# Performance work log

Hardware: AMD Instinct MI355X
Metric: run time of the kernel (lower is better)

Reference implementation:

```python
"""One inference step of a two-layer hybrid chunk-causal streaming encoder.

Layer i uses token mixer (i mod 2): layer 0 is a multi-scale causal pooling mixer
(PoolFormer style) and layer 1 is DSA-style sparse attention (lightning indexer with top-k
key selection, then gathered GQA softmax attention with rotary). Every layer is followed by a
squared-ReLU MLP. Pre-RMSNorm before each sub-layer, plain residual adds, one final RMSNorm.

Inputs:
  x_prompt   (BATCH, SEQ, D_MODEL)         first SEQ frames of BATCH new streams (pos 0..SEQ-1)
  x_sample   (DEC_BATCH, DEC_SEQ, D_MODEL) next frames of DEC_BATCH running streams
                                           (pos PAST_LEN..PAST_LEN+DEC_SEQ-1)
  state_pool (N_POOL_LAYERS, DEC_BATCH, POOL_STATE, D_MODEL)  last 15 normalised mixer-input rows
  cache_k    (N_ATTN_LAYERS, DEC_BATCH, PAST_LEN, N_KV_HEADS, HEAD_DIM)  rotary-applied keys
  cache_v    (N_ATTN_LAYERS, DEC_BATCH, PAST_LEN, N_KV_HEADS, HEAD_DIM)  values
  cache_kidx (N_ATTN_LAYERS, DEC_BATCH, PAST_LEN, IDX_DIM)               rotary-applied indexer keys
  weights (see setup_inputs).

Returns the tuple
  (y_prompt        (BATCH, SEQ, D_MODEL),
   y_sample        (DEC_BATCH, DEC_SEQ, D_MODEL),
   new_pool_prompt (N_POOL_LAYERS, BATCH, POOL_STATE, D_MODEL),
   new_pool_sample (N_POOL_LAYERS, DEC_BATCH, POOL_STATE, D_MODEL),
   new_k_prompt    (N_ATTN_LAYERS, BATCH, SEQ, N_KV_HEADS, HEAD_DIM),
   new_v_prompt    (N_ATTN_LAYERS, BATCH, SEQ, N_KV_HEADS, HEAD_DIM),
   new_kidx_prompt (N_ATTN_LAYERS, BATCH, SEQ, IDX_DIM),
   new_k_sample    (N_ATTN_LAYERS, DEC_BATCH, DEC_SEQ, N_KV_HEADS, HEAD_DIM),
   new_v_sample    (N_ATTN_LAYERS, DEC_BATCH, DEC_SEQ, N_KV_HEADS, HEAD_DIM),
   new_kidx_sample (N_ATTN_LAYERS, DEC_BATCH, DEC_SEQ, IDX_DIM))
"""
import jax, jax.numpy as jnp
from jax import lax

D_MODEL = 1024
BATCH = 32
SEQ = 2048
DEPTH = 2
DEC_BATCH = 16
DEC_SEQ = 64
PAST_LEN = 2048

CHUNK = 64
N_MIXERS = 2
N_POOL_LAYERS = (DEPTH + 1) // 2
N_ATTN_LAYERS = DEPTH // 2
POOL_WINDOWS = (2, 4, 8, 16)
N_POOL_GROUPS = 4
POOL_GROUP = D_MODEL // N_POOL_GROUPS
POOL_STATE = max(POOL_WINDOWS) - 1
N_HEADS = 16
HEAD_DIM = D_MODEL // N_HEADS
N_KV_HEADS = 4
KV_GROUP = N_HEADS // N_KV_HEADS
N_IDX_HEADS = 8
IDX_DIM = 64
TOPK_MAX = 256
Q_BLOCK = 128
ROPE_THETA = 10000.0
D_FF = 4 * D_MODEL
EPS = 1e-6
NEG = -1e30
Q_W = N_HEADS * HEAD_DIM
KV_W = N_KV_HEADS * HEAD_DIM
QI_W = N_IDX_HEADS * IDX_DIM
PROJ_W = Q_W + 2 * KV_W + QI_W + IDX_DIM + N_IDX_HEADS


def _rmsnorm(x, g):
    xf = x.astype(jnp.float32)
    xf = xf * lax.rsqrt(jnp.mean(xf * xf, axis=-1, keepdims=True) + EPS)
    return (xf * g.astype(jnp.float32)).astype(x.dtype)


def _rope(x, pos):
    d = x.shape[-1]
    inv_freq = 1.0 / (ROPE_THETA ** (jnp.arange(0, d, 2, dtype=jnp.float32) / d))
    ang = pos.astype(jnp.float32)[:, None] * inv_freq[None, :]
    c = jnp.cos(ang)[None, :, None, :]
    s = jnp.sin(ang)[None, :, None, :]
    xf = x.astype(jnp.float32)
    x1, x2 = xf[..., : d // 2], xf[..., d // 2:]
    return jnp.concatenate([x1 * c - x2 * s, x2 * c + x1 * s], axis=-1).astype(x.dtype)


def _pool_mixer(h, pos, past, w, scale):
    B, T, D = h.shape
    if past is None:
        past = jnp.zeros((B, POOL_STATE, D), h.dtype)
    padded = jnp.concatenate([past.astype(h.dtype), h], axis=1)
    cs = jnp.cumsum(padded.astype(jnp.float32), axis=1)
    cs0 = jnp.concatenate([jnp.zeros((B, 1, D), jnp.float32), cs], axis=1)
    P = POOL_STATE
    hf = h.astype(jnp.float32)
    outs = []
    for g, win in enumerate(POOL_WINDOWS):
        sl = slice(g * POOL_GROUP, (g + 1) * POOL_GROUP)
        wsum = cs0[:, P + 1: P + 1 + T, sl] - cs0[:, P + 1 - win: P + 1 - win + T, sl]
        cnt = jnp.minimum(pos + 1, win).astype(jnp.float32)[None, :, None]
        diff = (wsum / cnt - hf[..., sl]).astype(h.dtype)
        outs.append(diff @ w[g])
    y = jnp.concatenate(outs, axis=-1) * scale
    return y, padded[:, -POOL_STATE:]


def _dsa_attend(q, qi, wi, qpos, k, v, kidx, kpos, n_sel):
    B, T = q.shape[0], q.shape[1]
    logits = jnp.einsum('bthd,bsd->bths', qi.astype(jnp.float32), kidx.astype(jnp.float32)) * (IDX_DIM ** -0.5)
    score = jnp.einsum('bths,bth->bts', jax.nn.relu(logits), wi.astype(jnp.float32))
    qchunk = qpos // CHUNK
    adm = (kpos[None, :] // CHUNK) <= qchunk[:, None]
    score = jnp.where(adm[None], score, NEG)
    _, idx = lax.top_k(score, n_sel)
    valid = (kpos[idx] // CHUNK) <= qchunk[None, :, None]
    gather = jax.vmap(lambda a, i: a[i])
    kg = gather(k, idx)
    vg = gather(v, idx)
    qg = q.reshape(B, T, N_KV_HEADS, KV_GROUP, HEAD_DIM)
    s = jnp.einsum('btgrd,btkgd->btgrk', qg, kg).astype(jnp.float32) * (HEAD_DIM ** -0.5)
    s = jnp.where(valid[:, :, None, None, :], s, NEG)
    p = jax.nn.softmax(s, axis=-1).astype(v.dtype)
    o = jnp.einsum('btgrk,btkgd->btgrd', p, vg)
    return o.reshape(B, T, N_HEADS * HEAD_DIM)


def _attn_mixer(h, pos, past, w_in, w_o):
    B, T, _ = h.shape
    p = h @ w_in
    o0 = 0
    q = p[..., o0:o0 + Q_W].reshape(B, T, N_HEADS, HEAD_DIM); o0 += Q_W
    k = p[..., o0:o0 + KV_W].reshape(B, T, N_KV_HEADS, HEAD_DIM); o0 += KV_W
    v = p[..., o0:o0 + KV_W].reshape(B, T, N_KV_HEADS, HEAD_DIM); o0 += KV_W
    qi = p[..., o0:o0 + QI_W].reshape(B, T, N_IDX_HEADS, IDX_DIM); o0 += QI_W
    ki = p[..., o0:o0 + IDX_DIM].reshape(B, T, 1, IDX_DIM); o0 += IDX_DIM
    wi = p[..., o0:o0 + N_IDX_HEADS] * (N_IDX_HEADS ** -0.5)
    q = _rope(q, pos)
    k = _rope(k, pos)
    qi = _rope(qi, pos)
    ki = _rope(ki, pos)[:, :, 0]
    if past is None:
        k_all, v_all, ki_all = k, v, ki
    else:
        kc, vc, kic = past
        k_all = jnp.concatenate([kc, k.astype(kc.dtype)], axis=1)
        v_all = jnp.concatenate([vc, v.astype(vc.dtype)], axis=1)
        ki_all = jnp.concatenate([kic, ki.astype(kic.dtype)], axis=1)
    L = k_all.shape[1]
    kpos = jnp.arange(L, dtype=jnp.int32)
    n_sel = min(TOPK_MAX, L // 4)
    if T % Q_BLOCK == 0:
        nb = T // Q_BLOCK
        to_blocks = lambda a: jnp.moveaxis(a.reshape(B, nb, Q_BLOCK, *a.shape[2:]), 1, 0)
        xs = (to_blocks(q), to_blocks(qi), to_blocks(wi), pos.reshape(nb, Q_BLOCK))
        ob = lax.map(lambda a: _dsa_attend(a[0], a[1], a[2], a[3], k_all, v_all, ki_all, kpos, n_sel), xs)
        o = jnp.moveaxis(ob, 0, 1).reshape(B, T, N_HEADS * HEAD_DIM)
    else:
        o = _dsa_attend(q, qi, wi, pos, k_all, v_all, ki_all, kpos, n_sel)
    return o @ w_o, (k, v, ki)


def _mlp(h, w_up, w_down):
    u = jax.nn.relu(h @ w_up)
    return (u * u) @ w_down


def _trunk(x, pos, pool_past, attn_past, norm_mix, norm_mlp, norm_final, pool_w, pool_scale,
           attn_w_in, attn_w_o, mlp_w_up, mlp_w_down):
    pool_new, k_new, v_new, ki_new = [], [], [], []
    for i in range(DEPTH):
        h = _rmsnorm(x, norm_mix[i])
        j = i // N_MIXERS
        if i % N_MIXERS == 0:
            past = None if pool_past is None else pool_past[j]
            y, st = _pool_mixer(h, pos, past, pool_w[j], pool_scale[j])
            pool_new.append(st)
        else:
            past = None if attn_past is None else (attn_past[0][j], attn_past[1][j], attn_past[2][j])
            y, (kn, vn, kin) = _attn_mixer(h, pos, past, attn_w_in[j], attn_w_o[j])
            k_new.append(kn); v_new.append(vn); ki_new.append(kin)
        x = x + y.astype(x.dtype)
        x = x + _mlp(_rmsnorm(x, norm_mlp[i]), mlp_w_up[i], mlp_w_down[i]).astype(x.dtype)
    return (_rmsnorm(x, norm_final), jnp.stack(pool_new), jnp.stack(k_new), jnp.stack(v_new), jnp.stack(ki_new))


def setup_inputs(seed: int = 0) -> dict:
    key = jax.random.key(seed)
    ks = jax.random.split(key, 16)
    f32 = jnp.float32
    nrm = lambda k, shape, s: jax.random.normal(k, shape, f32) * s
    return {
        "x_prompt": nrm(ks[0], (BATCH, SEQ, D_MODEL), 1.0),
        "x_sample": nrm(ks[1], (DEC_BATCH, DEC_SEQ, D_MODEL), 1.0),
        "state_pool": nrm(ks[2], (N_POOL_LAYERS, DEC_BATCH, POOL_STATE, D_MODEL), 1.0),
        "cache_k": nrm(ks[3], (N_ATTN_LAYERS, DEC_BATCH, PAST_LEN, N_KV_HEADS, HEAD_DIM), 1.0),
        "cache_v": nrm(ks[4], (N_ATTN_LAYERS, DEC_BATCH, PAST_LEN, N_KV_HEADS, HEAD_DIM), 1.0),
        "cache_kidx": nrm(ks[5], (N_ATTN_LAYERS, DEC_BATCH, PAST_LEN, IDX_DIM), 1.0),
        "norm_mix": 1.0 + nrm(ks[6], (DEPTH, D_MODEL), 0.02),
        "norm_mlp": 1.0 + nrm(ks[7], (DEPTH, D_MODEL), 0.02),
        "norm_final": 1.0 + nrm(ks[8], (D_MODEL,), 0.02),
        "pool_w": nrm(ks[9], (N_POOL_LAYERS, N_POOL_GROUPS, POOL_GROUP, POOL_GROUP), POOL_GROUP ** -0.5),
        "pool_scale": 1.0 + nrm(ks[10], (N_POOL_LAYERS, D_MODEL), 0.02),
        "attn_w_in": nrm(ks[11], (N_ATTN_LAYERS, D_MODEL, PROJ_W), D_MODEL ** -0.5),
        "attn_w_o": nrm(ks[12], (N_ATTN_LAYERS, Q_W, D_MODEL), Q_W ** -0.5),
        "mlp_w_up": nrm(ks[13], (DEPTH, D_MODEL, D_FF), D_MODEL ** -0.5),
        "mlp_w_down": nrm(ks[14], (DEPTH, D_FF, D_MODEL), D_FF ** -0.5),
    }


def reference(x_prompt, x_sample, state_pool, cache_k, cache_v, cache_kidx, norm_mix, norm_mlp, norm_final,
              pool_w, pool_scale, attn_w_in, attn_w_o, mlp_w_up, mlp_w_down):
    T_p = x_prompt.shape[1]
    T_s = x_sample.shape[1]
    past_len = cache_k.shape[2]
    pos_p = jnp.arange(T_p, dtype=jnp.int32)
    pos_s = past_len + jnp.arange(T_s, dtype=jnp.int32)
    y_prompt, pool_p, k_p, v_p, ki_p = _trunk(
        x_prompt, pos_p, None, None, norm_mix, norm_mlp, norm_final, pool_w, pool_scale,
        attn_w_in, attn_w_o, mlp_w_up, mlp_w_down)
    y_sample, pool_s, k_s, v_s, ki_s = _trunk(
        x_sample, pos_s, state_pool, (cache_k, cache_v, cache_kidx), norm_mix, norm_mlp, norm_final,
        pool_w, pool_scale, attn_w_in, attn_w_o, mlp_w_up, mlp_w_down)
    return (y_prompt, y_sample, pool_p, pool_s, k_p, v_p, ki_p, k_s, v_s, ki_s)
```

## Files before the change

### kernel.hip

```cpp
#include <hip/hip_runtime.h>
#include <hip/hip_cooperative_groups.h>
#include <cstdio>
#include <cstdint>
namespace cg = cooperative_groups;

#define LAS __attribute__((address_space(3)))
#define DI __device__ __forceinline__
typedef unsigned short bf16_t;
typedef short bf16x8 __attribute__((ext_vector_type(8)));
typedef float f32x2 __attribute__((ext_vector_type(2)));
typedef float f32x4 __attribute__((ext_vector_type(4)));
typedef float f32x16 __attribute__((ext_vector_type(16)));
typedef unsigned u32x2 __attribute__((ext_vector_type(2)));
typedef unsigned u32x4 __attribute__((ext_vector_type(4)));
typedef __bf16 bfv2 __attribute__((ext_vector_type(2)));

constexpr int D = 1024, NP = 65536, NS = 1024, NR = NP + NS, TP = 2048, TS = 64, LS = 2112, DFF = 4096;
constexpr int NWIN = 2304;
constexpr int MASKW = 68;
constexpr float EPS = 1e-6f;
constexpr size_t O_Y = 0, O_POOLP = 68157440, O_POOLS = 68648960, O_KP = 68894720, O_VP = 85671936, O_KIP = 102449152,
                 O_KS = 106643456, O_VS = 106905600, O_KIS = 107167744;
constexpr size_t WS_WPOOL = 0;
constexpr size_t WS_WIN = WS_WPOOL + 524288;
// ... 75 lines not shown
    const size_t tstepA = 2 * hstepA, tstepB = 2 * hstepB;
    const unsigned ldsw = (unsigned)wid * 1024u;
    const int aoff = lds_byte(wr * 64 + fr, fq * 8), boff = lds_byte(wc * 32 + fr, fq * 8);
#define PG8_SA(b, h) (((b) * 2 + (h)) * HTB)
#define PG8_SB(b, h) ((4 + (b) * 2 + (h)) * HTB)
#define PG8_STAGE(bufoff, gbase, voff) do { _Pragma("unroll") for (int _i = 0; _i < 2; ++_i) \
        __builtin_amdgcn_global_load_lds((const unsigned*)((const char*)(gbase) + (voff)[_i]), (LAS unsigned*)(lds + (bufoff) + ldsw + _i * 8192), 16, 0, 0); } while (0)
#define PG8_LDA(dst, b, h) do { _Pragma("unroll") for (int m = 0; m < 4; ++m) _Pragma("unroll") for (int k = 0; k < 2; ++k) dst[m][k] = *(const LAS bf16x8*)(lds + PG8_SA(b, h) + aoff + m * 2048 + k * 1024); } while (0)
#define PG8_LDB(dst, b, h) do { _Pragma("unroll") for (int n = 0; n < 2; ++n) _Pragma("unroll") for (int k = 0; k < 2; ++k) dst[n][k] = *(const LAS bf16x8*)(lds + PG8_SB(b, h) + boff + n * 2048 + k * 1024); } while (0)
#define PG8_MMA(ai, bj, At, Bt) do { __builtin_amdgcn_s_setprio(1); _Pragma("unroll") for (int m = 0; m < 4; ++m) _Pragma("unroll") for (int n = 0; n < 2; ++n) _Pragma("unroll") for (int k = 0; k < 2; ++k) \
        acc[ai][bj][m][n] = __builtin_amdgcn_mfma_f32_16x16x32_bf16(Bt[n][k], At[m][k], acc[ai][bj][m][n], 0, 0, 0); __builtin_amdgcn_s_setprio(0); } while (0)
#define PG8_WAIT_V(n) asm volatile("s_waitcnt vmcnt(" #n ")" ::: "memory")
#define PG8_WAIT_L(n) asm volatile("s_waitcnt lgkmcnt(" #n ")" ::: "memory")
#define PG8_BAR __builtin_amdgcn_s_barrier()
#define PG8_SCHED __builtin_amdgcn_sched_barrier(0)
    Unit cur, nxt; int ui = 0;
    if (!S.next(0, cur)) return;
    f32x4 acc[2][2][4][2];
#pragma unroll
    for (int a = 0; a < 2; ++a)
#pragma unroll
        for (int b = 0; b < 2; ++b)
#pragma unroll
            for (int m = 0; m < 4; ++m)
#pragma unroll
                for (int n = 0; n < 2; ++n) acc[a][b][m][n] = (f32x4){0.f, 0.f, 0.f, 0.f};
    bf16x8 At[4][2], B0[2][2], B1[2][2];
    const char* cA = (const char*)g.A + (size_t)cur.pm * tstepA + (size_t)cur.pn * g.a_pn_bytes; const char* cB = (const char*)g.Bt + (size_t)cur.pn * tstepB;
    PG8_STAGE(PG8_SB(0, 0), cB, voffB); PG8_STAGE(PG8_SB(0, 1), cB + hstepB, voffB); PG8_STAGE(PG8_SA(0, 0), cA, voffA); PG8_STAGE(PG8_SA(0, 1), cA + hstepA, voffA);
    if (wr == 1) PG8_BAR;
    PG8_WAIT_V(2); PG8_BAR;
    PG8_STAGE(PG8_SB(1, 0), cB + kstep, voffB); PG8_STAGE(PG8_SA(1, 0), cA + kstep, voffA); PG8_STAGE(PG8_SB(1, 1), cB + hstepB + kstep, voffB);
    PG8_WAIT_V(6); PG8_BAR;
    for (;;) {
        const bool has_next = S.next(ui + 1, nxt);
        const char* nA = has_next ? (const char*)g.A + (size_t)nxt.pm * tstepA + (size_t)nxt.pn * g.a_pn_bytes : cA; const char* nB = has_next ? (const char*)g.Bt + (size_t)nxt.pn * tstepB : cB;
#pragma unroll 1
        for (int t = 0; t < nt; t += 2) {
            const bool last = (t == nt - 2);
            const char* a1 = cA + (size_t)(t + 1) * kstep;
            const char* a2 = last ? nA : cA + (size_t)(t + 2) * kstep; const char* b2 = last ? nB : cB + (size_t)(t + 2) * kstep;
            const char* a3 = a2 + kstep; const char* b3 = b2 + kstep;
            PG8_LDB(B0, 0, 0); PG8_LDB(B1, 0, 1); PG8_SCHED; PG8_LDA(At, 0, 0); PG8_STAGE(PG8_SA(1, 1), a1 + hstepA, voffA);
            PG8_WAIT_V(8); PG8_WAIT_L(0); PG8_BAR; PG8_MMA(0, 0, At, B0); PG8_MMA(0, 1, At, B1); PG8_BAR; PG8_SCHED;
            PG8_LDA(At, 0, 1); PG8_STAGE(PG8_SB(0, 0), b2, voffB); PG8_STAGE(PG8_SB(0, 1), b2 + hstepB, voffB); PG8_STAGE(PG8_SA(0, 0), a2, voffA);
            PG8_WAIT_V(8); PG8_WAIT_L(0); PG8_BAR; PG8_MMA(1, 0, At, B0); PG8_MMA(1, 1, At, B1); PG8_BAR; PG8_SCHED;
            PG8_LDB(B0, 1, 0); PG8_LDB(B1, 1, 1); PG8_SCHED; PG8_LDA(At, 1, 0); PG8_STAGE(PG8_SA(0, 1), a2 + hstepA, voffA);
            PG8_WAIT_V(8); PG8_WAIT_L(0); PG8_BAR; PG8_MMA(0, 0, At, B0); PG8_MMA(0, 1, At, B1); PG8_BAR; PG8_SCHED;
            PG8_LDA(At, 1, 1); PG8_STAGE(PG8_SB(1, 0), b3, voffB); PG8_STAGE(PG8_SB(1, 1), b3 + hstepB, voffB); PG8_STAGE(PG8_SA(1, 0), a3, voffA);
            PG8_WAIT_V(8); PG8_WAIT_L(0); PG8_BAR; PG8_MMA(1, 0, At, B0); PG8_MMA(1, 1, At, B1); PG8_BAR; PG8_SCHED;
        }
        if (wr == 0) PG8_BAR;
        E(acc, cur, wr, wc, fr, fq);
        if (!has_next) break;
#pragma unroll
        for (int a = 0; a < 2; ++a)
#pragma unroll
            for (int b = 0; b < 2; ++b)
#pragma unroll
                for (int m = 0; m < 4; ++m)
#pragma unroll
                    for (int n = 0; n < 2; ++n) acc[a][b][m][n] = (f32x4){0.f, 0.f, 0.f, 0.f};
        cur = nxt; cA = nA; cB = nB; ++ui;
        if (wr == 1) PG8_BAR;
    }
    PG8_WAIT_V(0);
    PG8_BAR;
#undef PG8_SA
#undef PG8_SB
#undef PG8_STAGE
#undef PG8_LDA
#undef PG8_LDB
#undef PG8_MMA
#undef PG8_WAIT_V
#undef PG8_WAIT_L
#undef PG8_BAR
#undef PG8_SCHED
}
}
using pg8::Unit;

DI float row_rstd(const float* ss, int row) {
    const f32x4* p = (const f32x4*)(ss + (size_t)row * 16);
    f32x4 a = p[0], b = p[1], c = p[2], d = p[3];
    const float s = ((a.x + a.y) + (a.z + a.w)) + ((b.x + b.y) + (b.z + b.w)) + ((c.x + c.y) + (c.z + c.w)) + ((d.x + d.y) + (d.z + d.w));
    return __builtin_amdgcn_rsqf(s * (1.0f / 1024.0f) + EPS);
}

template <bool HAS_SCALE, bool IN_F32>
struct EpiRes {
    const float* xin_p; const float* xin_s; bf16_t* X; const float* colscale; float* ss;
    DI void operator()(const f32x4 (&acc)[2][2][4][2], const Unit& u, int wr, int wc, int fr, int fq) const {
        const int col0 = u.pn * 256 + wc * 32 + 8 * fq;
        float sq[2][4];
#pragma unroll
        for (int ai = 0; ai < 2; ++ai)
#pragma unroll
            for (int m = 0; m < 4; ++m) sq[ai][m] = 0.f;
#pragma unroll
        for (int bj = 0; bj < 2; ++bj) {
            const int col = col0 + bj * 128;
            f32x4 sc0, sc1;
            if (HAS_SCALE) { sc0 = *(const f32x4*)(colscale + col); sc1 = *(const f32x4*)(colscale + col + 4); }
#pragma unroll
            for (int ai = 0; ai < 2; ++ai)
#pragma unroll
                for (int m = 0; m < 4; ++m) {
                    const int row = u.pm * 256 + ai * 128 + wr * 64 + m * 16 + fr;
                    bf16_t* xb = X + (size_t)row * D + col;
                    f32x4 x0, x1;
                    if (IN_F32) {
                        const float* xr = (row < NP) ? xin_p + (size_t)row * D : xin_s + (size_t)(row - NP) * D;
                        x0 = *(const f32x4*)(xr + col); x1 = *(const f32x4*)(xr + col + 4);
                    } else {
                        const u32x4 h = *(const u32x4*)xb;
                        x0 = (f32x4){__uint_as_float(h.x << 16), __uint_as_float(h.x & 0xffff0000u), __uint_as_float(h.y << 16), __uint_as_float(h.y & 0xffff0000u)};
                        x1 = (f32x4){__uint_as_float(h.z << 16), __uint_as_float(h.z & 0xffff0000u), __uint_as_float(h.w << 16), __uint_as_float(h.w & 0xffff0000u)};
                    }
                    f32x4 y0 = acc[ai][bj][m][0], y1 = acc[ai][bj][m][1];
                    if (HAS_SCALE) { y0 = y0 * sc0; y1 = y1 * sc1; }
                    x0 = x0 + y0; x1 = x1 + y1;
                    sq[ai][m] += (x0.x * x0.x + x0.y * x0.y) + (x0.z * x0.z + x0.w * x0.w) + (x1.x * x1.x + x1.y * x1.y) + (x1.z * x1.z + x1.w * x1.w);
                    u32x4 o; o.x = pk2(x0.x, x0.y); o.y = pk2(x0.z, x0.w); o.z = pk2(x1.x, x1.y); o.w = pk2(x1.z, x1.w);
                    *(u32x4*)xb = o;
                }
        }
#pragma unroll
        for (int ai = 0; ai < 2; ++ai)
#pragma unroll
            for (int m = 0; m < 4; ++m) {
                const int row = u.pm * 256 + ai * 128 + wr * 64 + m * 16 + fr;
                float q = sq[ai][m];
                q += __shfl_xor(q, 16); q += __shfl_xor(q, 32);
                if (fq == 0) ss[(size_t)row * 16 + u.pn * 4 + wc] = q;
            }
    }
};

struct EpiUp {
    const float* ss; bf16_t* U;
    DI void operator()(const f32x4 (&acc)[2][2][4][2], const Unit& u, int wr, int wc, int fr, int fq) const {
        const int col0 = u.pn * 256 + wc * 32 + 8 * fq;
#pragma unroll
        for (int ai = 0; ai < 2; ++ai)
#pragma unroll
            for (int m = 0; m < 4; ++m) {
                const int row = u.pm * 256 + ai * 128 + wr * 64 + m * 16 + fr;
                const float rstd = row_rstd(ss, row);
#pragma unroll
                for (int bj = 0; bj < 2; ++bj) {
                    f32x4 v0 = acc[ai][bj][m][0] * rstd, v1 = acc[ai][bj][m][1] * rstd;
                    float e[8] = {v0.x, v0.y, v0.z, v0.w, v1.x, v1.y, v1.z, v1.w};
#pragma unroll
                    for (int i = 0; i < 8; ++i) { const float r = fmaxf(e[i], 0.f); e[i] = r * r; }
                    u32x4 o; o.x = pk2(e[0], e[1]); o.y = pk2(e[2], e[3]); o.z = pk2(e[4], e[5]); o.w = pk2(e[6], e[7]);
                    *(u32x4*)(U + (size_t)row * DFF + col0 + bj * 128) = o;
                }
            }
    }
};

struct EpiWin {
    const float* ss; const float* rope;
    bf16_t *Q, *QI, *KP, *VTP, *KIP, *KS, *VTS, *KIS; float* WI; float* out;
    DI void operator()(const f32x4 (&acc)[2][2][4][2], const Unit& u, int wr, int wc, int fr, int fq) const {
        const int q8 = (wc & 1) * 4 + fq;
        const bool smp = u.pm >= 256;
#pragma unroll
        for (int ai = 0; ai < 2; ++ai)
#pragma unroll
            for (int m = 0; m < 4; ++m) {
                const int row = u.pm * 256 + ai * 128 + wr * 64 + m * 16 + fr;
                const float rstd = row_rstd(ss, row);
                int b, pos, L; size_t rl;
                if (smp) { const int rs = row - NP; b = rs >> 6; pos = 2048 + (rs & 63); L = LS; rl = rs; } else { b = row >> 11; pos = row & 2047; L = 2048; rl = row; }
                const f32x4 cs0 = *(const f32x4*)(rope + ((size_t)pos * 32 + 4 * q8) * 2), cs1 = *(const f32x4*)(rope + ((size_t)pos * 32 + 4 * q8) * 2 + 4);
                const float cc[4] = {cs0.x, cs0.z, cs1.x, cs1.z}, sn[4] = {cs0.y, cs0.w, cs1.y, cs1.w};
#pragma unroll
                for (int bj = 0; bj < 2; ++bj) {
                    const int blk = u.pn * 4 + bj * 2 + (wc >> 1);
                    const f32x4 v0 = acc[ai][bj][m][0] * rstd, v1 = acc[ai][bj][m][1] * rstd;
                    const float a0[4] = {v0.x, v0.y, v0.z, v0.w}, a1[4] = {v1.x, v1.y, v1.z, v1.w};
                    float r1[4], r2[4];
#pragma unroll
                    for (int i = 0; i < 4; ++i) { r1[i] = a0[i] * cc[i] - a1[i] * sn[i]; r2[i] = a1[i] * cc[i] + a0[i] * sn[i]; }
                    if (blk < 16) {
                        bf16_t* p = Q + (size_t)row * 1024 + blk * 64 + 4 * q8;
                        u32x2 lo = {pk2(r1[0] * 0.125f, r1[1] * 0.125f), pk2(r1[2] * 0.125f, r1[3] * 0.125f)}, hi = {pk2(r2[0] * 0.125f, r2[1] * 0.125f), pk2(r2[2] * 0.125f, r2[3] * 0.125f)};
                        *(u32x2*)p = lo; *(u32x2*)(p + 32) = hi;
                    } else if (blk < 20) {
                        const int g = blk - 16;
                        float* po = out + (smp ? O_KS : O_KP) + rl * 256 + g * 64 + 4 * q8;
                        *(f32x4*)po = (f32x4){r1[0], r1[1], r1[2], r1[3]}; *(f32x4*)(po + 32) = (f32x4){r2[0], r2[1], r2[2], r2[3]};
                        bf16_t* p = (smp ? KS : KP) + (((size_t)b * 4 + g) * L + pos) * 64 + 4 * q8;
                        u32x2 lo = {pk2(r1[0], r1[1]), pk2(r1[2], r1[3])}, hi = {pk2(r2[0], r2[1]), pk2(r2[2], r2[3])};
                        *(u32x2*)p = lo; *(u32x2*)(p + 32) = hi;
                    } else if (blk < 24) {
                        const int g = blk - 20;
                        float* po = out + (smp ? O_VS : O_VP) + rl * 256 + g * 64 + 8 * q8;
                        *(f32x4*)po = v0; *(f32x4*)(po + 4) = v1;
                        bf16_t* p = (smp ? VTS : VTP) + (((size_t)b * 4 + g) * 64 + 8 * q8) * L + pos;
                        const unsigned w0 = pk2(a0[0], a0[1]), w1 = pk2(a0[2], a0[3]), w2 = pk2(a1[0], a1[1]), w3 = pk2(a1[2], a1[3]);
                        p[0] = (bf16_t)w0; p[(size_t)L] = (bf16_t)(w0 >> 16); p[(size_t)2 * L] = (bf16_t)w1; p[(size_t)3 * L] = (bf16_t)(w1 >> 16);
                        p[(size_t)4 * L] = (bf16_t)w2; p[(size_t)5 * L] = (bf16_t)(w2 >> 16); p[(size_t)6 * L] = (bf16_t)w3; p[(size_t)7 * L] = (bf16_t)(w3 >> 16);
                    } else if (blk < 32) {
                        bf16_t* p = QI + (size_t)row * 512 + (blk - 24) * 64 + 4 * q8;
                        u32x2 lo = {pk2(r1[0] * 0.125f, r1[1] * 0.125f), pk2(r1[2] * 0.125f, r1[3] * 0.125f)}, hi = {pk2(r2[0] * 0.125f, r2[1] * 0.125f), pk2(r2[2] * 0.125f, r2[3] * 0.125f)};
                        *(u32x2*)p = lo; *(u32x2*)(p + 32) = hi;
                    } else if (blk == 32) {
                        float* po = out + (smp ? O_KIS : O_KIP) + rl * 64 + 4 * q8;
                        *(f32x4*)po = (f32x4){r1[0], r1[1], r1[2], r1[3]}; *(f32x4*)(po + 32) = (f32x4){r2[0], r2[1], r2[2], r2[3]};
                        bf16_t* p = (smp ? KIS : KIP) + ((size_t)b * L + pos) * 64 + 4 * q8;
                        u32x2 lo = {pk2(r1[0], r1[1]), pk2(r1[2], r1[3])}, hi = {pk2(r2[0], r2[1]), pk2(r2[2], r2[3])};
                        *(u32x2*)p = lo; *(u32x2*)(p + 32) = hi;
                    } else if (blk == 33 && q8 == 0) {
                        const float s = 0.35355339059327373f;
                        float* p = WI + (size_t)row * 8;
                        *(f32x4*)p = v0 * s; *(f32x4*)(p + 4) = v1 * s;
                    }
                }
            }
    }
};

DI int win_rowmap(int n) {
    const bool roped = (n < 1280) || (n >= 1536 && n < 2112);
    if (!roped) return n;
    const int j = n & 63, base = n & ~63;
    return base + (j < 32 ? 8 * (j >> 2) + (j & 3) : 8 * ((j - 32) >> 2) + 4 + (j & 3));
}
template <bool WINMAP>
DI void transpose_item(const float* W, int K, int N, bf16_t* WT, LAS float* scr, int item, int lane, const float* gk = nullptr) {
    const int nblk = (N + 31) / 32, kb = item / nblk, nb = item % nblk, k0 = 64 * kb, n0 = 32 * nb;
    const int ncol = n0 + (lane & 31);
#pragma unroll 8
    for (int i = 0; i < 32; ++i) { const int kk = 2 * i + (lane >> 5); float v = (ncol < N) ? W[(size_t)(k0 + kk) * N + ncol] : 0.f; if (gk) v *= gk[k0 + kk]; scr[kk * 33 + (lane & 31)] = v; }
    asm volatile("s_waitcnt lgkmcnt(0)" ::: "memory");
    const int c = lane & 7;
#pragma unroll
    for (int j = 0; j < 4; ++j) {
        const int nl = (lane >> 3) + 8 * j, n = n0 + nl;
        const LAS float* s = scr + (8 * c) * 33 + nl;
        u32x4 o; o.x = pk2(s[0], s[33]); o.y = pk2(s[2 * 33], s[3 * 33]); o.z = pk2(s[4 * 33], s[5 * 33]); o.w = pk2(s[6 * 33], s[7 * 33]);
        if (n < N) { const int rowo = WINMAP ? win_rowmap(n) : n; *(u32x4*)(WT + (size_t)rowo * K + k0 + 8 * c) = o; }
    }
    asm volatile("s_waitcnt lgkmcnt(0)" ::: "memory");
}

DI void phase0(const Args& a, LAS unsigned char* lds, int part, int vb, int VG) {
    const int tid = threadIdx.x, wave = tid >> 6, lane = tid & 63, G = VG;
    LAS float* scr = (LAS float*)(lds + wave * 8448);
    unsigned char* ws = a.ws;
    const int gw = vb * 8 + wave, NGW = G * 8;
    const bool pa = part & 1, pb = part & 2, pc = part & 4;
    constexpr int I_POOL = 4 * 4 * 8, I_WIN = 16 * 67, I_WO = 16 * 32, I_UP = 16 * 128, I_DN = 64 * 32;
    constexpr int NITEMS = I_POOL + I_WIN + I_WO + 2 * I_UP + 2 * I_DN;
    for (int it = gw; it < NITEMS; it += NGW) {
        int r = it;
        if (r < I_POOL) { if (!pa) continue; const int g = r >> 5; transpose_item<false>(a.in[9] + (size_t)g * 65536, 256, 256, (bf16_t*)(ws + WS_WPOOL) + (size_t)g * 65536, scr, r & 31, lane); continue; } r -= I_POOL;
        if (r < I_WIN) { if (!pb) continue; transpose_item<true>(a.in[11], 1024, 2120, (bf16_t*)(ws + WS_WIN), scr, r, lane, a.in[6] + D); continue; } r -= I_WIN;
        if (r < I_WO) { if (!pb) continue; transpose_item<false>(a.in[12], 1024, 1024, (bf16_t*)(ws + WS_WO), scr, r, lane); continue; } r -= I_WO;
        if (r < 2 * I_UP) { const int l = r / I_UP; if (!(l ? pb : pc)) continue; transpose_item<false>(a.in[13] + (size_t)l * 4194304, 1024, 4096, (bf16_t*)(ws + (l ? WS_WUP1 : WS_WUP0)), scr, r % I_UP, lane, a.in[7] + (size_t)l * D); continue; } r -= 2 * I_UP;
        { const int l = r / I_DN; if (!(l ? pb : pc)) continue; transpose_item<false>(a.in[14] + (size_t)l * 4194304, 4096, 1024, (bf16_t*)(ws + (l ? WS_WDN1 : WS_WDN0)), scr, r % I_DN, lane); }
    }
    if (!pb) return;
    const int gt = vb * 512 + tid, NGT = G * 512;
    { u32x4* z = (u32x4*)((bf16_t*)(ws + WS_WIN) + (size_t)2120 * 1024); const int n16 = (NWIN - 2120) * 1024 * 2 / 16;
      for (int i = gt; i < n16; i += NGT) z[i] = (u32x4){0u, 0u, 0u, 0u}; }
    { float* rt = (float*)(ws + WS_ROPE);
      for (int i = gt; i < LS * 32; i += NGT) {
          const int pos = i >> 5, f = i & 31;
          double inv = 1.0; for (int k = 0; k < f; ++k) inv *= 0.7498942093324559;
          double rev = (double)pos * inv * 0.15915494309189535; rev -= __builtin_rint(rev);
          const float fr = (float)rev;
          rt[2 * i] = __builtin_amdgcn_cosf(fr); rt[2 * i + 1] = __builtin_amdgcn_sinf(fr);
      } }
    { const float* src = a.in[5]; bf16_t* dst = (bf16_t*)(ws + WS_KIS);
      for (int i = gt; i < 16 * 2048 * 8; i += NGT) {
          const int b = i >> 14, s = (i >> 3) & 2047, d8 = i & 7;
          const f32x4 v0 = *(const f32x4*)(src + (size_t)i * 8), v1 = *(const f32x4*)(src + (size_t)i * 8 + 4);
          u32x4 o = {pk2(v0.x, v0.y), pk2(v0.z, v0.w), pk2(v1.x, v1.y), pk2(v1.z, v1.w)};
          *(u32x4*)(dst + ((size_t)b * LS + s) * 64 + d8 * 8) = o;
      } }
    { const float* src = a.in[3]; bf16_t* dst = (bf16_t*)(ws + WS_KS);
      for (int i = gt; i < 16 * 2048 * 4 * 8; i += NGT) {
          const int d8 = i & 7, g = (i >> 3) & 3, s = (i >> 5) & 2047, b = i >> 16;
          const f32x4 v0 = *(const f32x4*)(src + (size_t)i * 8), v1 = *(const f32x4*)(src + (size_t)i * 8 + 4);
          u32x4 o = {pk2(v0.x, v0.y), pk2(v0.z, v0.w), pk2(v1.x, v1.y), pk2(v1.z, v1.w)};
          *(u32x4*)(dst + (((size_t)b * 4 + g) * LS + s) * 64 + d8 * 8) = o;
      } }
    { const float* src = a.in[4]; bf16_t* dst = (bf16_t*)(ws + WS_VTS);
      for (int i = gt; i < 16 * 4 * 256 * 64; i += NGT) {
          const int d = i & 63, s8 = (i >> 6) & 255, g = (i >> 14) & 3, b = i >> 16;
          const float* p = src + (((size_t)b * 2048 + s8 * 8) * 4 + g) * 64 + d;
          float v[8];
#pragma unroll
          for (int j = 0; j < 8; ++j) v[j] = p[(size_t)j * 256];
          u32x4 o = {pk2(v[0], v[1]), pk2(v[2], v[3]), pk2(v[4], v[5]), pk2(v[6], v[7])};
          *(u32x4*)(dst + (((size_t)b * 4 + g) * 64 + d) * LS + s8 * 8) = o;
      } }
}

DI void phase1(const Args& a, LAS unsigned char* lds) {
    const int tid = threadIdx.x, half = tid >> 8, ht = tid & 255, wv = ht >> 6, lane = tid & 63, G = gridDim.x;
    LAS float* rs = (LAS float*)(lds) + half * 64;
    const float* gmix = a.in[6];
    bf16_t* Dout = (bf16_t*)(a.ws + WS_HA);
    const int c = 4 * ht;
    const f32x4 gq = *(const f32x4*)(gmix + c);
    const int win = 2 << wv;
    for (int base = blockIdx.x * 2; base < 2080; base += 2 * G) {
        const int it = base + half;
        const bool smp = it >= 2048;
        int b, t0, T; const float* xs; size_t rowbase;
        if (smp) { b = (it - 2048) >> 1; t0 = ((it - 2048) & 1) * 32; T = TS; xs = a.in[1] + (size_t)b * TS * D; rowbase = (size_t)NP + b * TS; }
        else { b = it >> 6; t0 = (it & 63) * 32; T = TP; xs = a.in[0] + (size_t)b * TP * D; rowbase = (size_t)b * TP; }
        const float* past = a.in[2] + (size_t)b * 15 * D;
        __syncthreads();
        for (int i = wv; i < 47; i += 4) {
            const int t = t0 + i - 15;
            if (t >= 0) {
                const f32x4* xr = (const f32x4*)(xs + (size_t)t * D) + lane;
                float s = 0.f;
#pragma unroll
                for (int j = 0; j < 4; ++j) { const f32x4 v = xr[64 * j]; s += (v.x * v.x + v.y * v.y) + (v.z * v.z + v.w * v.w); }
#pragma unroll
                for (int o = 1; o < 64; o <<= 1) s += __shfl_xor(s, o);
                if (lane == 0) rs[i] = __builtin_amdgcn_rsqf(s * (1.0f / 1024.0f) + EPS);
            }
        }
        __syncthreads();
        auto hrow = [&](int r) -> f32x4 {
            const int t = t0 + r;
            if (t < 0) { if (smp) return *(const f32x4*)(past + (size_t)(15 + t) * D + c); return (f32x4){0.f, 0.f, 0.f, 0.f}; }
            const f32x4 v = *(const f32x4*)(xs + (size_t)t * D + c);
            return v * rs[r + 15] * gq;
        };
        f32x4 S = {0.f, 0.f, 0.f, 0.f};
        for (int j = 1; j < win; ++j) S = S + hrow(-j);
        float* pout = a.out + (smp ? O_POOLS : O_POOLP) + (size_t)b * 15 * D + c;
#pragma unroll 4
        for (int r = 0; r < 32; ++r) {
            const f32x4 hv = hrow(r);
            S = S + hv;
            const int t = t0 + r;
            const int cnt = smp ? win : (t + 1 < win ? t + 1 : win);
            const float inv = 1.0f / (float)cnt;
            const f32x4 dv = S * inv - hv;
            u32x2 o = {pk2(dv.x, dv.y), pk2(dv.z, dv.w)};
            *(u32x2*)(Dout + (rowbase + t) * D + c) = o;
            if (t >= T - 15) *(f32x4*)(pout + (size_t)(t - (T - 15)) * D) = hv;
            S = S - hrow(r - win + 1);
        }
    }
}

DI unsigned fkey(float s) { s = s + 0.0f; const unsigned u = __float_as_uint(s); return (u & 0x80000000u) ? ~u : (u | 0x80000000u); }
DI unsigned row16_sum(unsigned v) {
    v += (unsigned)__builtin_amdgcn_update_dpp(0, (int)v, 0xB1, 0xf, 0xf, false);
    v += (unsigned)__builtin_amdgcn_update_dpp(0, (int)v, 0x4E, 0xf, 0xf, false);
    v += (unsigned)__builtin_amdgcn_update_dpp(0, (int)v, 0x124, 0xf, 0xf, false);
    v += (unsigned)__builtin_amdgcn_update_dpp(0, (int)v, 0x128, 0xf, 0xf, false);
    return v;
}
DI unsigned row16_max(unsigned v) {
    v = max(v, (unsigned)__builtin_amdgcn_update_dpp(0, (int)v, 0xB1, 0xf, 0xf, false));
    v = max(v, (unsigned)__builtin_amdgcn_update_dpp(0, (int)v, 0x4E, 0xf, 0xf, false));
    v = max(v, (unsigned)__builtin_amdgcn_update_dpp(0, (int)v, 0x124, 0xf, 0xf, false));
    v = max(v, (unsigned)__builtin_amdgcn_update_dpp(0, (int)v, 0x128, 0xf, 0xf, false));
    return v;
}
DI float unkey(unsigned k) { return __uint_as_float((k & 0x80000000u) ? (k & 0x7fffffffu) : ~k); }
DI unsigned count_ge(const unsigned (&kk)[66], unsigned c) {
    unsigned cnt = 0u;
#pragma unroll
    for (int t = 0; t < 66; ++t) asm volatile("v_cmp_ge_u32 vcc, %1, %2\n\tv_addc_co_u32 %0, vcc, 0, %0, vcc" : "+v"(cnt) : "v"(kk[t]), "v"(c) : "vcc");
    return cnt;
}
DI void select_write(const unsigned (&kk)[66], int nk, int hf, int j32, unsigned* mr) {
    unsigned mxk = 0u, mnk = 0xffffffffu;
#pragma unroll
    for (int t = 0; t < 66; ++t) { mxk = max(mxk, kk[t]); mnk = min(mnk, kk[t] - 1u); }
    mxk = row16_max(mxk); mnk = ~row16_max(~mnk);
    { const unsigned m0 = max((unsigned)__builtin_amdgcn_readlane((int)mxk, 0), (unsigned)__builtin_amdgcn_readlane((int)mxk, 16));
      const unsigned m1 = max((unsigned)__builtin_amdgcn_readlane((int)mxk, 32), (unsigned)__builtin_amdgcn_readlane((int)mxk, 48));
      mxk = hf ? m1 : m0;
      const unsigned n0 = min((unsigned)__builtin_amdgcn_readlane((int)mnk, 0), (unsigned)__builtin_amdgcn_readlane((int)mnk, 16));
      const unsigned n1 = min((unsigned)__builtin_amdgcn_readlane((int)mnk, 32), (unsigned)__builtin_amdgcn_readlane((int)mnk, 48));
      mnk = (hf ? n1 : n0) + 1u; }
    unsigned lo = mnk, hi = mxk + 1u;
    unsigned tau = 0u, thr = 0u; bool done = false;
    for (int it = 0; it < 80; ++it) {
        const unsigned span = hi - lo;
        unsigned c = (it < 16) ? fkey(0.5f * unkey(lo) + 0.5f * unkey(hi - 1u)) : lo + (span >> 1);
        c = max(c, lo + 1u); c = min(c, hi - 1u);
        if (done || span < 2u) c = lo;
        unsigned cnt = row16_sum(count_ge(kk, c));
        const unsigned nlo = (unsigned)__builtin_amdgcn_readlane((int)cnt, 0) + (unsigned)__builtin_amdgcn_readlane((int)cnt, 16);
        const unsigned nhi = (unsigned)__builtin_amdgcn_readlane((int)cnt, 32) + (unsigned)__builtin_amdgcn_readlane((int)cnt, 48);
        const unsigned n = hf ? nhi : nlo;
        if (!done) {
            if (span < 2u) { done = true; tau = lo; thr = 0u; }
            else if (n == 256u) { done = true; thr = c; tau = c; }
            else if (n > 256u) lo = c;
            else hi = c;
        }
        if (__ballot(!done) == 0ull) break;
    }
    done = thr != 0u;
    unsigned w[3] = {0u, 0u, 0u};
    if (__ballot(!done) == 0ull) {
#pragma unroll
        for (int t = 0; t < 66; ++t) {
            const unsigned long long bs = __ballot(kk[t] >= thr);
            const unsigned sw = hf ? (unsigned)(bs >> 32) : (unsigned)bs;
            if (j32 == (t & 31)) w[t >> 5] = sw;
        }
    } else {
        unsigned glo = 0u, ghi = 0u;
#pragma unroll
        for (int t = 0; t < 66; ++t) { const unsigned long long b = __ballot(kk[t] > tau); glo += __popc((unsigned)b); ghi += __popc((unsigned)(b >> 32)); }
        const unsigned r0 = 256u - (hf ? ghi : glo);
        unsigned tk = 0u;
        const unsigned below_mask = (1u << j32) - 1u;
#pragma unroll
        for (int t = 0; t < 66; ++t) {
            if (t < nk) {
                const bool eq = kk[t] == tau;
                const unsigned long long be = __ballot(eq);
                const unsigned e = hf ? (unsigned)(be >> 32) : (unsigned)be;
                const bool take = eq && (tk + __popc(e & below_mask) < r0);
                tk += __popc(e);
                const unsigned long long bs = __ballot((kk[t] > tau) || take);
                const unsigned sw = hf ? (unsigned)(bs >> 32) : (unsigned)bs;
                if (j32 == (t & 31)) w[t >> 5] = sw;
            }
        }
    }
    mr[j32] = w[0]; mr[32 + j32] = w[1];
    if (j32 < 2) mr[64 + j32] = w[2];
}
DI void phase_index(const Args& a, LAS unsigned char* lds) {
    const int tid = threadIdx.x, wave = __builtin_amdgcn_readfirstlane(tid >> 6), lane = tid & 63, hf = lane >> 5, j32 = lane & 31, G = gridDim.x;
    const bf16_t* QI = (const bf16_t*)(a.ws + WS_QI); const float* WI = (const float*)(a.ws + WS_WI);
    unsigned* MASK = (unsigned*)(a.ws + WS_MASK);
    LAS unsigned* lk = (LAS unsigned*)(lds + wave * 16896) + lane;
    constexpr int NIT = 32 + 2048;
    for (int base = 0, rnd = 0; base < NIT; base += G, ++rnd) {
        const int idx = (rnd & 1) ? (G - 1 - (int)blockIdx.x) : (int)blockIdx.x;
        const int pos = base + idx;
        if (pos >= NIT) continue;
        int nkt, rowbase; const bf16_t* KI;
        if (pos < 32) { const int b = pos >> 1; nkt = 66; rowbase = NP + b * 64 + (pos & 1) * 32; KI = (const bf16_t*)(a.ws + WS_KIS) + (size_t)b * LS * 64; }
        else { const int p = pos - 32, c = 31 - (p >> 6), b = (p & 63) >> 1; nkt = 2 * (c + 1); rowbase = b * 2048 + c * 64 + (p & 1) * 32; KI = (const bf16_t*)(a.ws + WS_KIP) + (size_t)b * 2048 * 64; }
        const int row0 = rowbase + wave * 4;
        unsigned* mr0 = MASK + (size_t)(row0 + hf) * MASKW; unsigned* mr1 = MASK + (size_t)(row0 + 2 + hf) * MASKW;
        if (nkt <= 8) {
            const unsigned w = (j32 < nkt) ? 0xffffffffu : 0u;
            mr0[j32] = w; mr0[32 + j32] = 0u; mr1[j32] = w; mr1[32 + j32] = 0u;
            if (j32 < 2) { mr0[64 + j32] = 0u; mr1[64 + j32] = 0u; }
            continue;
        }
        int nk = nkt; asm volatile("" : "+s"(nk));
        const int qq = 2 * (j32 >> 4) + ((j32 >> 2) & 1), hh = 4 * ((j32 >> 3) & 1) + (j32 & 3);
        bf16x8 aq[4];
        { const bf16_t* p = QI + (size_t)(row0 + qq) * 512 + hh * 64 + 8 * hf;
#pragma unroll
          for (int jj = 0; jj < 4; ++jj) aq[jj] = *(const bf16x8*)(p + 16 * jj); }
        float wv0[8], wv1[8];
        { const float* p0 = WI + (size_t)(row0 + hf) * 8; const float* p1 = WI + (size_t)(row0 + 2 + hf) * 8;
          const f32x4 x0 = *(const f32x4*)p0, x1 = *(const f32x4*)(p0 + 4), y0 = *(const f32x4*)p1, y1 = *(const f32x4*)(p1 + 4);
          wv0[0] = x0.x; wv0[1] = x0.y; wv0[2] = x0.z; wv0[3] = x0.w; wv0[4] = x1.x; wv0[5] = x1.y; wv0[6] = x1.z; wv0[7] = x1.w;
          wv1[0] = y0.x; wv1[1] = y0.y; wv1[2] = y0.z; wv1[3] = y0.w; wv1[4] = y1.x; wv1[5] = y1.y; wv1[6] = y1.z; wv1[7] = y1.w; }
        const char* kbase = (const char*)KI;
        const unsigned koff = (unsigned)(j32 * 64 + 8 * hf) * 2u;
        unsigned kk[66];
#pragma unroll
        for (int g = 0; g < 17; ++g) {
#pragma unroll
            for (int u = 0; u < 4; ++u) if (4 * g + u < 66) kk[4 * g + u] = 0u;
            if (4 * g < nk) {
                bf16x8 bt[4][4];
#pragma unroll
                for (int u = 0; u < 4; ++u) { const int tt = (4 * g + u < nk) ? 4 * g + u : nk - 1; const char* p = kbase + (size_t)tt * 4096 + koff;
#pragma unroll
                    for (int jj = 0; jj < 4; ++jj) bt[u][jj] = *(const bf16x8*)(p + 32 * jj); }
#pragma unroll
                for (int u = 0; u < 4; ++u) {
                    const int t = 4 * g + u;
                    if (t < 66) {
                        f32x16 acc;
#pragma unroll
                        for (int i = 0; i < 16; ++i) acc[i] = 0.f;
#pragma unroll
                        for (int jj = 0; jj < 4; ++jj) acc = __builtin_amdgcn_mfma_f32_32x32x16_bf16(aq[jj], bt[u][jj], acc, 0, 0, 0);
                        float s0 = 0.f, s1 = 0.f;
#pragma unroll
                        for (int i = 0; i < 8; ++i) {
                            s0 = __builtin_fmaf(__int_as_float(max(__float_as_int(acc[i]), 0)), wv0[i], s0);
                            s1 = __builtin_fmaf(__int_as_float(max(__float_as_int(acc[8 + i]), 0)), wv1[i], s1);
                        }
                        const bool live = t < nk;
                        kk[t] = live ? fkey(s0) : 0u;
                        lk[t * 64] = live ? fkey(s1) : 0u;
                    }
                }
            } else {
#pragma unroll
                for (int u = 0; u < 4; ++u) if (4 * g + u < 66) lk[(4 * g + u) * 64] = 0u;
            }
            __builtin_amdgcn_sched_barrier(0);
        }
        select_write(kk, nk, hf, j32, mr0);
#pragma unroll
        for (int t = 0; t < 66; ++t) kk[t] = lk[t * 64];
        select_write(kk, nk, hf, j32, mr1);
    }
}

DI void phase_attn(const Args& a, LAS unsigned char* lds) {
    const int tid = threadIdx.x, wave = __builtin_amdgcn_readfirstlane(tid >> 6), lane = tid & 63, hf = lane >> 5, j32 = lane & 31, G = gridDim.x;
    const bf16_t* Q = (const bf16_t*)(a.ws + WS_Q);
    const unsigned* MASK = (const unsigned*)(a.ws + WS_MASK);
    bf16_t* O = (bf16_t*)(a.ws + WS_HA);
    constexpr int NIT = 64 + 4096;
    constexpr float LOG2E = 1.4426950408889634f;
    constexpr int RS = 144, RSV = 528, KREG = 256 * RS, BUFB = KREG + 64 * RSV;
    const int th = wave >> 2, hd = wave & 3;
    const int pik = (j32 & 0x13) | ((j32 & 8) >> 1) | ((j32 & 4) << 1);
    const bf16x8 ones = {0x3f80, 0x3f80, 0x3f80, 0x3f80, 0x3f80, 0x3f80, 0x3f80, 0x3f80};
    const unsigned kread = (unsigned)(pik * RS + 16 * hf), vread = (unsigned)(KREG + j32 * RSV + 16 * hf);
    for (int base = 0, rnd = 0; base < NIT; base += G, ++rnd) {
        const int idx = (rnd & 1) ? (G - 1 - (int)blockIdx.x) : (int)blockIdx.x;
        const int pos = base + idx;
        if (pos >= NIT) continue;
        int nst, rowbase, L, g; const bf16_t *Kb, *Vt;
        if (pos < 64) { const int b = pos >> 2; g = pos & 3; nst = 33; L = LS; rowbase = NP + b * 64;
            Kb = (const bf16_t*)(a.ws + WS_KS) + ((size_t)b * 4 + g) * LS * 64; Vt = (const bf16_t*)(a.ws + WS_VTS) + ((size_t)b * 4 + g) * 64 * LS; }
        else { const int p = pos - 64, c = 31 - (p >> 7), b = (p & 127) >> 2; g = p & 3; nst = c + 1; L = 2048; rowbase = b * 2048 + c * 64;
            Kb = (const bf16_t*)(a.ws + WS_KP) + ((size_t)b * 4 + g) * 2048 * 64; Vt = (const bf16_t*)(a.ws + WS_VTP) + ((size_t)b * 4 + g) * 64 * 2048; }
        const int nbig = (nst + 3) >> 2;
        const int row = rowbase + th * 32 + j32, head = 4 * g + hd;
        bf16x8 qf[4];
        { const bf16_t* p = Q + (size_t)row * 1024 + head * 64 + 8 * hf;
#pragma unroll
          for (int jj = 0; jj < 4; ++jj) qf[jj] = *(const bf16x8*)(p + 16 * jj); }
        const unsigned* mrow = MASK + (size_t)row * MASKW;
        u32x4 kr[4], vr[4];
        auto stage_load = [&](int bs) __attribute__((always_inline)) {
#pragma unroll
            for (int i = 0; i < 4; ++i) {
                const int cid = tid + 512 * i;
                int kr_row = bs * 256 + (cid >> 3); kr_row = kr_row < L ? kr_row : L - 1;
                kr[i] = *(const u32x4*)(Kb + (size_t)kr_row * 64 + (cid & 7) * 8);
                int vcol = bs * 256 + (cid & 31) * 8; vcol = vcol < L - 8 ? vcol : L - 8;
                vr[i] = *(const u32x4*)(Vt + (size_t)(cid >> 5) * L + vcol);
            }
        };
        auto stage_store = [&](LAS unsigned char* buf) __attribute__((always_inline)) {
#pragma unroll
            for (int i = 0; i < 4; ++i) {
                const int cid = tid + 512 * i;
                *(LAS u32x4*)(buf + (cid >> 3) * RS + (cid & 7) * 16) = kr[i];
                *(LAS u32x4*)(buf + KREG + (cid >> 5) * RSV + (cid & 31) * 16) = vr[i];
            }
        };
        stage_load(0);
        f32x16 o0, o1, lacc;
#pragma unroll
        for (int i = 0; i < 16; ++i) { o0[i] = 0.f; o1[i] = 0.f; lacc[i] = 0.f; }
        float mrun = -1e30f;
        u32x4 mwa = *(const u32x4*)mrow, mwb = *(const u32x4*)(mrow + 4);
        __syncthreads();
        stage_store(lds);
        __syncthreads();
        for (int bs = 0; bs < nbig; ++bs) {
            LAS unsigned char* cur = lds + (bs & 1) * BUFB;
            const bool more = bs + 1 < nbig;
            if (more) stage_load(bs + 1);
            const unsigned mw8[8] = {mwa.x, mwa.y, mwa.z, mwa.w, mwb.x, mwb.y, mwb.z, mwb.w};
            if (more) { mwa = *(const u32x4*)(mrow + 8 * (bs + 1)); mwb = *(const u32x4*)(mrow + 8 * (bs + 1) + 4); }
            const int nv = (nst - 4 * bs) < 4 ? (nst - 4 * bs) : 4;
#pragma unroll
            for (int j = 0; j < 4; ++j) {
                if (j < nv) {
                    f32x16 sc[2];
                    {
                        bf16x8 kf[2][4];
#pragma unroll
                        for (int tt = 0; tt < 2; ++tt)
#pragma unroll
                            for (int jj = 0; jj < 4; ++jj) kf[tt][jj] = *(const LAS bf16x8*)(cur + kread + (j * 64 + tt * 32) * RS + 32 * jj);
#pragma unroll
                        for (int tt = 0; tt < 2; ++tt)
#pragma unroll
                            for (int i = 0; i < 16; ++i) sc[tt][i] = 0.f;
                        __builtin_amdgcn_s_setprio(1);
#pragma unroll
                        for (int jj = 0; jj < 4; ++jj)
#pragma unroll
                            for (int tt = 0; tt < 2; ++tt) sc[tt] = __builtin_amdgcn_mfma_f32_32x32x16_bf16(kf[tt][jj], qf[jj], sc[tt], 0, 0, 0);
                        __builtin_amdgcn_s_setprio(0);
                    }
                    float mx = __builtin_fmaxf(sc[0][0], sc[1][0]);
#pragma unroll
                    for (int i = 1; i < 16; ++i) mx = __builtin_fmaxf(__builtin_fmaxf(mx, sc[0][i]), sc[1][i]);
                    mx = xhalf_max(mx);
                    if (__ballot(mx > mrun + 8.0f) != 0ull) {
                        const float mnew = fmaxf(mrun, mx);
                        const float alpha = __builtin_amdgcn_exp2f((mrun - mnew) * LOG2E);
                        mrun = mnew;
#pragma unroll
                        for (int i = 0; i < 16; ++i) { o0[i] *= alpha; o1[i] *= alpha; lacc[i] *= alpha; }
                    }
                    const float nm = -mrun * LOG2E;
#pragma unroll
                    for (int tt = 0; tt < 2; ++tt) {
                        const unsigned mw = mw8[2 * j + tt] >> (8 * hf);
                        float p[16];
#pragma unroll
                        for (int i = 0; i < 16; ++i) {
                            const float e = __builtin_amdgcn_exp2f(__builtin_fmaf(sc[tt][i], LOG2E, nm));
                            const unsigned msk = (unsigned)__builtin_amdgcn_sbfe((int)mw, (i & 7) + 16 * (i >> 3), 1);
                            p[i] = __uint_as_float(__float_as_uint(e) & msk);
                        }
#pragma unroll
                        for (int s2 = 0; s2 < 2; ++s2) {
                            u32x4 pw = {pk2(p[8 * s2], p[8 * s2 + 1]), pk2(p[8 * s2 + 2], p[8 * s2 + 3]), pk2(p[8 * s2 + 4], p[8 * s2 + 5]), pk2(p[8 * s2 + 6], p[8 * s2 + 7])};
                            const bf16x8 pf = __builtin_bit_cast(bf16x8, pw);
                            const bf16x8 v0 = *(const LAS bf16x8*)(cur + vread + (j * 64 + tt * 32 + 16 * s2) * 2);
                            const bf16x8 v1 = *(const LAS bf16x8*)(cur + vread + 32 * RSV + (j * 64 + tt * 32 + 16 * s2) * 2);
                            o0 = __builtin_amdgcn_mfma_f32_32x32x16_bf16(v0, pf, o0, 0, 0, 0);
                            o1 = __builtin_amdgcn_mfma_f32_32x32x16_bf16(v1, pf, o1, 0, 0, 0);
                            lacc = __builtin_amdgcn_mfma_f32_32x32x16_bf16(ones, pf, lacc, 0, 0, 0);
                        }
                    }
                }
            }
            if (more) stage_store(lds + ((bs & 1) ^ 1) * BUFB);
            __syncthreads();
        }
        const float inv = 1.0f / lacc[0];
        bf16_t* op = O + (size_t)row * 1024 + head * 64 + 4 * hf;
#pragma unroll
        for (int q = 0; q < 4; ++q) {
            u32x2 x0 = {pk2(o0[4 * q] * inv, o0[4 * q + 1] * inv), pk2(o0[4 * q + 2] * inv, o0[4 * q + 3] * inv)};
            u32x2 x1 = {pk2(o1[4 * q] * inv, o1[4 * q + 1] * inv), pk2(o1[4 * q + 2] * inv, o1[4 * q + 3] * inv)};
            *(u32x2*)(op + 8 * q) = x0; *(u32x2*)(op + 32 + 8 * q) = x1;
        }
    }
}

DI void phase_final(const Args& a) {
    const int tid = threadIdx.x, wave = tid >> 6, lane = tid & 63, G = gridDim.x;
// ... 200 lines not shown
```

Before: 4.303 ms.

## Stage normalized pooling-mixer rows in LDS as bf16 for window sums

The pooling phase now gives each whole block one 32-row tile. It loads the 47 input rows once into registers, computes each row's RMS scale, and writes the normalized, gated rows to LDS as bf16. The sliding-window averages then read those LDS rows, with each thread handling two columns. Before, the inputs were re-read from global memory three times: for the norm, for the added row and for the row leaving the window. The cost is about 96KB of LDS per block and rounding the mixer inputs to bf16, which also lowers the precision of the fp32 pool-state outputs.

```diff
diff --git a/kernel.hip b/kernel.hip
--- a/kernel.hip
+++ b/kernel.hip
@@ -401,54 +401,71 @@
 }
 
 DI void phase1(const Args& a, LAS unsigned char* lds) {
-    const int tid = threadIdx.x, half = tid >> 8, ht = tid & 255, wv = ht >> 6, lane = tid & 63, G = gridDim.x;
-    LAS float* rs = (LAS float*)(lds) + half * 64;
+    const int tid = threadIdx.x, wave = tid >> 6, lane = tid & 63, G = gridDim.x;
+    LAS bf16_t* H = (LAS bf16_t*)lds;
     const float* gmix = a.in[6];
     bf16_t* Dout = (bf16_t*)(a.ws + WS_HA);
-    const int c = 4 * ht;
-    const f32x4 gq = *(const f32x4*)(gmix + c);
-    const int win = 2 << wv;
-    for (int base = blockIdx.x * 2; base < 2080; base += 2 * G) {
-        const int it = base + half;
+    f32x4 gq[4];
+#pragma unroll
+    for (int j = 0; j < 4; ++j) gq[j] = *(const f32x4*)(gmix + 4 * lane + 256 * j);
+    const int c2 = 2 * tid;
+    const int win = 2 << (tid >> 7);
+    for (int it = blockIdx.x; it < 2080; it += G) {
         const bool smp = it >= 2048;
         int b, t0, T; const float* xs; size_t rowbase;
         if (smp) { b = (it - 2048) >> 1; t0 = ((it - 2048) & 1) * 32; T = TS; xs = a.in[1] + (size_t)b * TS * D; rowbase = (size_t)NP + b * TS; }
         else { b = it >> 6; t0 = (it & 63) * 32; T = TP; xs = a.in[0] + (size_t)b * TP * D; rowbase = (size_t)b * TP; }
         const float* past = a.in[2] + (size_t)b * 15 * D;
         __syncthreads();
-        for (int i = wv; i < 47; i += 4) {
-            const int t = t0 + i - 15;
-            if (t >= 0) {
-                const f32x4* xr = (const f32x4*)(xs + (size_t)t * D) + lane;
-                float s = 0.f;
-#pragma unroll
-                for (int j = 0; j < 4; ++j) { const f32x4 v = xr[64 * j]; s += (v.x * v.x + v.y * v.y) + (v.z * v.z + v.w * v.w); }
-#pragma unroll
-                for (int o = 1; o < 64; o <<= 1) s += __shfl_xor(s, o);
-                if (lane == 0) rs[i] = __builtin_amdgcn_rsqf(s * (1.0f / 1024.0f) + EPS);
+        f32x4 v[6][4];
+#pragma unroll
+        for (int q = 0; q < 6; ++q) {
+            const int i = wave + 8 * q, t = t0 + i - 15;
+            if (i < 47) {
+                const float* src = (t >= 0) ? xs + (size_t)t * D : (smp ? past + (size_t)(15 + t) * D : xs);
+#pragma unroll
+                for (int j = 0; j < 4; ++j) v[q][j] = *(const f32x4*)(src + 4 * lane + 256 * j);
             }
         }
+#pragma unroll
+        for (int q = 0; q < 6; ++q) {
+            const int i = wave + 8 * q, t = t0 + i - 15;
+            if (i < 47) {
+                float sm = 0.f;
+#pragma unroll
+                for (int j = 0; j < 4; ++j) sm += (v[q][j].x * v[q][j].x + v[q][j].y * v[q][j].y) + (v[q][j].z * v[q][j].z + v[q][j].w * v[q][j].w);
+#pragma unroll
+                for (int o = 1; o < 64; o <<= 1) sm += __shfl_xor(sm, o);
+                const float rstd = __builtin_amdgcn_rsqf(sm * (1.0f / 1024.0f) + EPS);
+#pragma unroll
+                for (int j = 0; j < 4; ++j) {
+                    f32x4 h;
+                    if (t >= 0) h = v[q][j] * rstd * gq[j];
+                    else if (smp) h = v[q][j];
+                    else h = (f32x4){0.f, 0.f, 0.f, 0.f};
+                    u32x2 o = {pk2(h.x, h.y), pk2(h.z, h.w)};
+                    *(LAS u32x2*)(H + i * 1024 + 4 * lane + 256 * j) = o;
+                }
+            }
+        }
         __syncthreads();
-        auto hrow = [&](int r) -> f32x4 {
-            const int t = t0 + r;
-            if (t < 0) { if (smp) return *(const f32x4*)(past + (size_t)(15 + t) * D + c); return (f32x4){0.f, 0.f, 0.f, 0.f}; }
-            const f32x4 v = *(const f32x4*)(xs + (size_t)t * D + c);
-            return v * rs[r + 15] * gq;
+        auto hrow = [&](int r) -> f32x2 {
+            const unsigned w = *(const LAS unsigned*)(H + (r + 15) * 1024 + c2);
+            return (f32x2){__uint_as_float(w << 16), __uint_as_float(w & 0xffff0000u)};
         };
-        f32x4 S = {0.f, 0.f, 0.f, 0.f};
+        f32x2 S = {0.f, 0.f};
         for (int j = 1; j < win; ++j) S = S + hrow(-j);
-        float* pout = a.out + (smp ? O_POOLS : O_POOLP) + (size_t)b * 15 * D + c;
-#pragma unroll 4
+        float* pout = a.out + (smp ? O_POOLS : O_POOLP) + (size_t)b * 15 * D + c2;
+#pragma unroll 8
         for (int r = 0; r < 32; ++r) {
-            const f32x4 hv = hrow(r);
+            const f32x2 hv = hrow(r);
             S = S + hv;
             const int t = t0 + r;
             const int cnt = smp ? win : (t + 1 < win ? t + 1 : win);
             const float inv = 1.0f / (float)cnt;
-            const f32x4 dv = S * inv - hv;
-            u32x2 o = {pk2(dv.x, dv.y), pk2(dv.z, dv.w)};
-            *(u32x2*)(Dout + (rowbase + t) * D + c) = o;
-            if (t >= T - 15) *(f32x4*)(pout + (size_t)(t - (T - 15)) * D) = hv;
+            const f32x2 dv = S * inv - hv;
+            *(unsigned*)(Dout + (rowbase + t) * D + c2) = pk2(dv.x, dv.y);
+            if (t >= T - 15) *(f32x2*)(pout + (size_t)(t - (T - 15)) * D) = hv;
             S = S - hrow(r - win + 1);
         }
     }
```

New measurement: 4.193 ms. -2.6%, faster.
